# Optimization experiments

Measured on AMD Instinct MI355X. Metric: run time of the kernel, lower is better.

Reference implementation:

```python
import jax, jax.numpy as jnp
from jax import lax

D_MODEL = 1024
BATCH = 8
SEQ = 2048
DEPTH = 2

CTX_LEN = 256
GRID_W = 64
N_MOD = 9
D_FF = 2816
EPS = 1e-6
A_HEADS = 4
A_HEAD_DIM = 128
A_WIDTH = A_HEADS * A_HEAD_DIM
MLSTM_CHUNK = 128
CONV_W = 3
B_GROUPS = 4
B_GROUP_DIM = 128
B_WIDTH = B_GROUPS * B_GROUP_DIM
SGU_CHUNK = 128
EVEN_IN = 4 * A_WIDTH + 4 * A_HEADS + 2 * B_WIDTH
EVEN_MIX = A_WIDTH + B_WIDTH
C_HEADS = 16
C_KV_HEADS = 4
C_GROUP = C_HEADS // C_KV_HEADS
C_HEAD_DIM = 64
WINDOW = 128
ATTN_BLOCK = 128
ODD_QKV = (C_HEADS + 2 * C_KV_HEADS) * C_HEAD_DIM
ROPE_BASE = 10000.0
N_EVEN = (DEPTH + 1) // 2
N_ODD = DEPTH // 2


f32 = jnp.float32


def _rms_norm(t):
    tf = t.astype(f32)
    return (tf * lax.rsqrt(jnp.mean(tf * tf, axis=-1, keepdims=True) + EPS)).astype(t.dtype)


def _modulation(s, w, b):
    m = s @ w + b
    return m.reshape(s.shape[0], N_MOD, 1, D_MODEL)


def _modulate(h, shift, scale):
    return _rms_norm(h) * (1.0 + scale) + shift


def _swiglu(h, w_in, w_out):
    g, u = jnp.split(h @ w_in, 2, axis=-1)
    return (jax.nn.silu(g) * u) @ w_out


def _axial_rope_tables(T):
    rows = T // GRID_W
    row, col = jnp.meshgrid(jnp.arange(rows), jnp.arange(GRID_W), indexing='ij')
    n_freq = C_HEAD_DIM // 4
    inv = ROPE_BASE ** (-jnp.arange(n_freq, dtype=f32) / n_freq)
    ang = jnp.concatenate([row.reshape(-1, 1).astype(f32) * inv,
                           col.reshape(-1, 1).astype(f32) * inv], axis=-1)
    return jnp.cos(ang), jnp.sin(ang)


def _apply_rope(t, cos, sin):
    x1, x2 = t[..., 0::2], t[..., 1::2]
    cs = cos[None, :, None, :].astype(t.dtype)
    sn = sin[None, :, None, :].astype(t.dtype)
    return jnp.stack([x1 * cs - x2 * sn, x1 * sn + x2 * cs], axis=-1).reshape(t.shape)


def _centred_depthwise_conv(x, w):
    C = x.shape[-1]
    return lax.conv_general_dilated(x, w[:, None, :].astype(x.dtype), window_strides=(1,),
                                    padding=[(CONV_W // 2, CONV_W // 2)],
                                    dimension_numbers=('NWC', 'WIO', 'NWC'),
                                    feature_group_count=C)


def _zero_state(B_):
    return (jnp.zeros((B_, A_HEADS, A_HEAD_DIM, A_HEAD_DIM), f32),
            jnp.zeros((B_, A_HEADS, A_HEAD_DIM), f32),
            jnp.zeros((B_, A_HEADS), f32))


def _mlstm_chunkwise(q, k, v, ig, lf, state):
    B_, H, T, d = q.shape
    L = MLSTM_CHUNK
    N = T // L
    q = q.reshape(B_, H, N, L, d)
    k = k.reshape(B_, H, N, L, d)
    v = v.reshape(B_, H, N, L, d)
    ig = ig.reshape(B_, H, N, L)
    b = jnp.cumsum(lf.reshape(B_, H, N, L), axis=-1)
    g = b[..., -1]
    a = g[..., None] - b + ig
    m_loc = jnp.max(a, axis=-1)
    w = jnp.exp(a - m_loc[..., None])
    C_loc = jnp.einsum('bhnl,bhnld,bhnle->bhnde', w, k, v)
    n_loc = jnp.einsum('bhnl,bhnld->bhnd', w, k)

    def step(carry, xs):
        C, n, m = carry
        g_j, m_loc_j, C_loc_j, n_loc_j = xs
        m_new = jnp.maximum(g_j + m, m_loc_j)
        dec = jnp.exp(g_j + m - m_new)
        add = jnp.exp(m_loc_j - m_new)
        C_new = dec[..., None, None] * C + add[..., None, None] * C_loc_j
        n_new = dec[..., None] * n + add[..., None] * n_loc_j
        return (C_new, n_new, m_new), (C, n, m)

    xs = (jnp.moveaxis(g, 2, 0), jnp.moveaxis(m_loc, 2, 0),
          jnp.moveaxis(C_loc, 2, 0), jnp.moveaxis(n_loc, 2, 0))
    final, (C_prev, n_prev, m_prev) = lax.scan(step, state, xs)
    C_prev = jnp.moveaxis(C_prev, 0, 2)
    n_prev = jnp.moveaxis(n_prev, 0, 2)
    m_prev = jnp.moveaxis(m_prev, 0, 2)

    e = b + m_prev[..., None]
    tril = jnp.tril(jnp.ones((L, L), dtype=bool))
    Dm = jnp.where(tril, b[..., :, None] - b[..., None, :] + ig[..., None, :], -jnp.inf)
    m_t = jnp.maximum(e, jnp.max(Dm, axis=-1))
    S = jnp.einsum('bhntd,bhnsd->bhnts', q, k) * jnp.exp(Dm - m_t[..., None])
    inter = jnp.exp(e - m_t)
    num = (jnp.einsum('bhnts,bhnse->bhnte', S, v)
           + inter[..., None] * jnp.einsum('bhntd,bhnde->bhnte', q, C_prev))
    den = jnp.sum(S, axis=-1) + inter * jnp.einsum('bhntd,bhnd->bhnt', q, n_prev)
    h = num / jnp.maximum(jnp.abs(den), jnp.exp(-m_t))[..., None]
    return h.reshape(B_, H, T, d), final


def _flip(ts):
    return tuple(jnp.flip(t, axis=2) for t in ts)


def _even_stream_inputs(n, w_in, conv_w, gate_b):
    B_, T, _ = n.shape
    p = n @ w_in
    qk, v, o, gates, uv = jnp.split(
        p, [2 * A_WIDTH, 3 * A_WIDTH, 4 * A_WIDTH, 4 * A_WIDTH + 4 * A_HEADS], axis=-1)
    q, k = jnp.split(jax.nn.silu(_centred_depthwise_conv(qk, conv_w)), 2, axis=-1)

    def heads(t):
        return t.reshape(B_, T, A_HEADS, A_HEAD_DIM).transpose(0, 2, 1, 3).astype(f32)

    q, k, v = heads(q), heads(k) * (A_HEAD_DIM ** -0.5), heads(v)
    gt = (gates.astype(f32) + gate_b.reshape(-1).astype(f32)).reshape(B_, T, 4, A_HEADS).transpose(2, 0, 3, 1)
    fwd = (gt[0], jax.nn.log_sigmoid(gt[1]))
    bwd = (gt[2], jax.nn.log_sigmoid(gt[3]))
    return (q, k, v), fwd, bwd, o, uv


def _spatial_gating(uv, norm_g, ws, sb):
    u, v = jnp.split(jax.nn.gelu(uv), 2, axis=-1)
    v = _rms_norm(v) * norm_g
    B_, T, _ = v.shape
    vb = v.reshape(B_, T // SGU_CHUNK, SGU_CHUNK, B_GROUPS, B_GROUP_DIM)
    mixed = jnp.einsum('gpq,bnqgc->bnpgc', ws, vb) + sb.T[:, :, None]
    return u * mixed.reshape(B_, T, B_WIDTH)


def _even_output(hsum, o, uv, mnorm, sgu_g, ws, sb, w_out):
    B_, H, T, d = hsum.shape
    hn = hsum * lax.rsqrt(jnp.mean(hsum * hsum, axis=-1, keepdims=True) + EPS) * mnorm[None, :, None, :].astype(f32)
    h_a = jax.nn.sigmoid(o) * hn.transpose(0, 2, 1, 3).reshape(B_, T, A_WIDTH).astype(o.dtype)
    h_b = _spatial_gating(uv, sgu_g, ws, sb)
    return jnp.concatenate([h_a, h_b], axis=-1) @ w_out


def _even_mixer(nx, nc, w_in, w_out, conv_w, gate_b, mnorm, sgu_g, ws, sb, need_ctx):
    qkv_c, fw_c, bw_c, o_c, uv_c = _even_stream_inputs(nc, w_in, conv_w, gate_b)
    qkv_x, fw_x, bw_x, o_x, uv_x = _even_stream_inputs(nx, w_in, conv_w, gate_b)
    zero = _zero_state(nx.shape[0])
    hc_f, st_f = _mlstm_chunkwise(*qkv_c, *fw_c, zero)
    hc_b, st_b = _mlstm_chunkwise(*_flip(qkv_c), *_flip(bw_c), zero)
    hx_f, _ = _mlstm_chunkwise(*qkv_x, *fw_x, st_f)
    hx_b, _ = _mlstm_chunkwise(*_flip(qkv_x), *_flip(bw_x), st_b)
    yx = _even_output(hx_f + jnp.flip(hx_b, axis=2), o_x, uv_x, mnorm, sgu_g, ws, sb, w_out)
    yc = None
    if need_ctx:
        yc = _even_output(hc_f + jnp.flip(hc_b, axis=2), o_c, uv_c, mnorm, sgu_g, ws, sb, w_out)
    return yx, yc


def _softmax_with_sink(sink, *scores):
    ref = scores[0]
    s0 = jnp.broadcast_to(sink[None, :, :, None, None].astype(f32), ref.shape[:-1] + (1,))
    p = jax.nn.softmax(jnp.concatenate([s0] + [s.astype(f32) for s in scores], axis=-1), axis=-1)
    parts = []
    off = 1
    for s in scores:
        parts.append(p[..., off:off + s.shape[-1]])
        off += s.shape[-1]
    return parts


def _window_attention(q, k, v, kc, vc, sink):
    B_, T, _, _ = q.shape
    nb = T // ATTN_BLOCK
    scale = C_HEAD_DIM ** -0.5
    qb = (q * scale).reshape(B_, nb, ATTN_BLOCK, C_KV_HEADS, C_GROUP, C_HEAD_DIM).transpose(1, 0, 2, 3, 4, 5)
    pad = ((0, 0), (ATTN_BLOCK, ATTN_BLOCK), (0, 0), (0, 0))
    kp, vp = jnp.pad(k, pad), jnp.pad(v, pad)
    offs = jnp.arange(ATTN_BLOCK)
    band_offs = jnp.arange(3 * ATTN_BLOCK) - ATTN_BLOCK

    def block(args):
        qj, j = args
        start = j * ATTN_BLOCK
        kj = lax.dynamic_slice_in_dim(kp, start, 3 * ATTN_BLOCK, axis=1)
        vj = lax.dynamic_slice_in_dim(vp, start, 3 * ATTN_BLOCK, axis=1)
        qpos = start + offs
        kpos = start + band_offs
        valid = (jnp.abs(qpos[:, None] - kpos[None, :]) <= WINDOW) & (kpos[None, :] >= 0) & (kpos[None, :] < T)
        s_band = jnp.where(valid, jnp.einsum('bqhgd,bkhd->bhgqk', qj, kj).astype(f32), -jnp.inf)
        s_ctx = jnp.einsum('bqhgd,bkhd->bhgqk', qj, kc)
        p_ctx, p_band = _softmax_with_sink(sink, s_ctx, s_band)
        return (jnp.einsum('bhgqk,bkhd->bqhgd', p_ctx.astype(vc.dtype), vc)
                + jnp.einsum('bhgqk,bkhd->bqhgd', p_band.astype(vj.dtype), vj))

    out = lax.map(block, (qb, jnp.arange(nb)))
    return out.transpose(1, 0, 2, 3, 4, 5).reshape(B_, T, C_HEADS * C_HEAD_DIM)


def _context_attention(qc, kc, vc, sink):
    B_, Tc = qc.shape[:2]
    q = (qc * (C_HEAD_DIM ** -0.5)).reshape(B_, Tc, C_KV_HEADS, C_GROUP, C_HEAD_DIM)
    (p,) = _softmax_with_sink(sink, jnp.einsum('bqhgd,bkhd->bhgqk', q, kc))
    return jnp.einsum('bhgqk,bkhd->bqhgd', p.astype(vc.dtype), vc).reshape(B_, Tc, C_HEADS * C_HEAD_DIM)


def _odd_mixer(nx, nc, w_qkv, w_out, sink, cos, sin, need_ctx):
    B_, T, _ = nx.shape
    Tc = nc.shape[1]
    qdim = C_HEADS * C_HEAD_DIM
    kvdim = C_KV_HEADS * C_HEAD_DIM
    q, k, v = jnp.split(nx @ w_qkv, [qdim, qdim + kvdim], axis=-1)
    q = _apply_rope(q.reshape(B_, T, C_HEADS, C_HEAD_DIM), cos, sin)
    k = _apply_rope(k.reshape(B_, T, C_KV_HEADS, C_HEAD_DIM), cos, sin)
    v = v.reshape(B_, T, C_KV_HEADS, C_HEAD_DIM)
    kc, vc = jnp.split(nc @ w_qkv[:, qdim:], 2, axis=-1)
    kc = kc.reshape(B_, Tc, C_KV_HEADS, C_HEAD_DIM)
    vc = vc.reshape(B_, Tc, C_KV_HEADS, C_HEAD_DIM)
    sink = sink.reshape(C_KV_HEADS, C_GROUP)
    yx = _window_attention(q, k, v, kc, vc, sink) @ w_out
    yc = None
    if need_ctx:
        qc = (nc @ w_qkv[:, :qdim]).reshape(B_, Tc, C_HEADS, C_HEAD_DIM)
        yc = _context_attention(qc, kc, vc, sink) @ w_out
    return yx, yc


def setup_inputs(seed: int = 0) -> dict:
    key = jax.random.key(seed)
    ks = jax.random.split(key, 20)
    D = D_MODEL

    def nrm(k, shape, scale):
        return jax.random.normal(k, shape, jnp.float32) * scale
# ... rest of the reference not shown
```

## Files before the change

### kernel.hip

```cpp
#include <hip/hip_runtime.h>
#include <hip/hip_cooperative_groups.h>
#include <cstdio>
#include <cstdint>
namespace cg = cooperative_groups;
namespace pg8 {
#define PG8_LAS __attribute__((address_space(3)))
typedef unsigned short bf16_t;
typedef short bf16x8 __attribute__((ext_vector_type(8)));
typedef float f32x4 __attribute__((ext_vector_type(4)));
typedef unsigned u32x4 __attribute__((ext_vector_type(4)));
constexpr int BM = 256, BK = 64, HALF = 128, HTB = HALF * BK * 2  , STAGE_BYTES = 8 * HTB, NXCD = 8, WGM = 8;

__host__ __device__ __forceinline__ int lds_byte(int r, int c) { const int st = (r >> 4) * 2 + (c >> 5), rr = r & 15, cc = c & 31, ob = rr * 64 + cc * 2; return st * 1024 + (ob ^ (((ob >> 9) & 1) << 5)); }
__host__ __device__ __forceinline__ void stage_rc(int b, int& R, int& C) { const int st = b / 1024, sb = b % 1024, swz = sb ^ (((sb >> 9) & 1) << 5); R = (st >> 1) * 16 + swz / 64; C = (st & 1) * 32 + (swz % 64) / 2; }
__host__ __device__ __forceinline__ int perm32(int rho) { const int n = rho >> 4, i = rho & 15; return 8 * (i >> 2) + 4 * n + (i & 3); }

struct Unit { int pm, pn, k0, nt; };
struct Gemm { const bf16_t* A; const bf16_t* Bt; int M, N, K; };

struct StaticOrder {
    int nM, nN, nwg, G, c, ntf;
    __host__ __device__ void init(int M, int N, int G_, int c_, int K_) { nM = M / BM; nN = N / BM; nwg = nM * nN; G = G_; c = c_; ntf = K_ / BK; }
    __host__ __device__ __forceinline__ bool next(int i, Unit& u) const {
        const long L = (long)i * G + c; if (L >= nwg) return false;
// ... 366 lines not shown
        r -= n2;
        { const int kb = r / 32, nb = r % 32;
          if (grp == 1) tr_item(KA(even_w_out), 1024, kb * 64, nb * 32, (bf16_t*)(ws + WS_WEOUT), 1024, nb * 32, scr, lane);
          else tr_item(KA(odd_w_out), 1024, kb * 64, nb * 32, (bf16_t*)(ws + WS_WOOUT), 1024, nb * 32, scr, lane); }
    }
}

__device__ __forceinline__ void p0_phase(LAS unsigned char* lds) {
    int tid_ = threadIdx.x; asm volatile("" : "+v"(tid_)); const int tid = tid_, lane = tid & 63, wid = __builtin_amdgcn_readfirstlane(tid >> 6), G = gridDim.x;
    unsigned char* ws = KA(ws);
    {
        LAS float* s = (LAS float*)lds;
        LAS float* red = (LAS float*)(lds + 36864);
        for (int i = tid; i < 9 * 1024; i += NTHREADS) { const float v = (i < 8192) ? KA(c)[i] : KA(c_ctx)[i - 8192]; s[i] = v / (1.f + expf(-v)); }
        __syncthreads();
        float* mod = (float*)(ws + WS_MOD);
        for (int tile = blockIdx.x; tile < 288; tile += G) {
            const int l = tile / 144, cg = tile % 144, n = cg * 64 + lane, kg = wid;
            float acc[9];
#pragma unroll
            for (int bi = 0; bi < 9; ++bi) acc[bi] = 0.f;
            const float* wp = KA(ada_w) + ((size_t)l * 1024 + kg * 128) * 9216 + n;
#pragma unroll 4
            for (int kk = 0; kk < 128; ++kk) {
                const float w = wp[(size_t)kk * 9216];
#pragma unroll
                for (int bi = 0; bi < 9; ++bi) acc[bi] += s[bi * 1024 + kg * 128 + kk] * w;
            }
#pragma unroll
            for (int bi = 0; bi < 9; ++bi) red[(kg * 9 + bi) * 64 + lane] = acc[bi];
            __syncthreads();
            for (int i = tid; i < 576; i += NTHREADS) {
                const int bi = i >> 6, cc = i & 63; float sum = 0.f;
#pragma unroll
                for (int k2 = 0; k2 < 8; ++k2) sum += red[(k2 * 9 + bi) * 64 + cc];
                mod[((size_t)l * 9 + bi) * 9216 + cg * 64 + cc] = sum + KA(ada_b)[l * 9216 + cg * 64 + cc];
            }
            __syncthreads();
        }
    }
    {
        const int gt = blockIdx.x * NTHREADS + tid, GT = G * NTHREADS;
        float* wg = (float*)(ws + WS_WG);
        for (int i = gt; i < 16 * 1024; i += GT) { const int g = i >> 10, k = i & 1023; wg[i] = KA(even_w_in)[(size_t)k * 3088 + 2048 + g]; }
        float* rope = (float*)(ws + WS_ROPE);
        for (int i = gt; i < 64 * 16; i += GT) { const int pos = i >> 4, f = i & 15; const float inv = powf(10000.f, -(float)f / 16.f); const float ang = (float)pos * inv; rope[2 * i] = cosf(ang); rope[2 * i + 1] = sinf(ang); }
    }
    convert_group(lds, 0, blockIdx.x * 8, G * 8);
}

template <bool GATES>
__device__ __forceinline__ void norm_phase(LAS unsigned char* lds, const float* hx, const float* hc, bf16_t* A0, const float* modl, int shift_i, int scale_i, int nrows,
                                           const float* wg, const float* gate_b, float* gates, float* copy_c) {
    int tid_ = threadIdx.x; asm volatile("" : "+v"(tid_)); const int tid = tid_, lane = tid & 63, wid = __builtin_amdgcn_readfirstlane(tid >> 6), G = gridDim.x;
    LAS float* wgs = (LAS float*)lds;
    if (GATES) { for (int i = tid; i < 16 * 1024 / 4; i += NTHREADS) ((LAS f32x4*)wgs)[i] = ((const f32x4*)wg)[i]; __syncthreads(); }
    const int R0 = blockIdx.x * 8 + wid, RS = G * 8;
    f32x4 vn[4], pn[4];
#define NORM_LOAD(R_) do { const bool isx_ = (R_) < MX; const float* src_ = isx_ ? hx + (size_t)(R_) * D : hc + (size_t)((R_) - MX) * D; \
        _Pragma("unroll") for (int j = 0; j < 4; ++j) { vn[j] = *(const f32x4*)(src_ + 256 * j + 4 * lane); \
            pn[j] = (copy_c && !isx_) ? *(const f32x4*)(copy_c + (size_t)((R_) - MX) * D + 256 * j + 4 * lane) : (f32x4){0.f, 0.f, 0.f, 0.f}; } } while (0)
    if (R0 < nrows) NORM_LOAD(R0);
    for (int R = R0; R < nrows; R += RS) {
        const bool isx = R < MX;
        const int bi = isx ? (R >> 11) : 8;
        const float* mb = modl + (size_t)bi * 9216;
        f32x4 v[4]; float ss = 0.f;
#pragma unroll
        for (int j = 0; j < 4; ++j) { v[j] = vn[j] + pn[j];
            if (copy_c && !isx) *(f32x4*)((float*)hc + (size_t)(R - MX) * D + 256 * j + 4 * lane) = v[j];
            ss += (v[j][0] * v[j][0] + v[j][1] * v[j][1]) + (v[j][2] * v[j][2] + v[j][3] * v[j][3]); }
        if (R + RS < nrows) NORM_LOAD(R + RS);
        const float rstd = 1.0f / sqrtf(wave_sum(ss) * (1.f / D) + EPS);
#pragma unroll
        for (int j = 0; j < 4; ++j) {
            const f32x4 sc = *(const f32x4*)(mb + scale_i * 1024 + 256 * j + 4 * lane), sh = *(const f32x4*)(mb + shift_i * 1024 + 256 * j + 4 * lane);
            v[j] = v[j] * rstd * (sc + 1.f) + sh;
            u32x2 w; w.x = pk2(v[j][0], v[j][1]); w.y = pk2(v[j][2], v[j][3]);
            *(u32x2*)(A0 + (size_t)R * D + 256 * j + 4 * lane) = w;
        }
        if (GATES) {
            float mine = 0.f;
#pragma unroll 1
            for (int g = 0; g < 16; ++g) {
                float d = 0.f;
#pragma unroll
                for (int j = 0; j < 4; ++j) { const f32x4 w = *(const LAS f32x4*)(wgs + g * 1024 + 256 * j + 4 * lane); d += (v[j][0] * w[0] + v[j][1] * w[1]) + (v[j][2] * w[2] + v[j][3] * w[3]); }
                d = wave_sum(d);
                if (lane == g) mine = d;
            }
            if (lane < 16) gates[(size_t)R * 16 + lane] = mine + gate_b[lane];
        }
    }
    if (GATES) __syncthreads();
}

__device__ __forceinline__ void qkprep_phase(LAS unsigned char* lds, const bf16_t* P, const float* convw, bf16_t* Qc, bf16_t* Kc, bf16_t* KcT) {
    int tid_ = threadIdx.x; asm volatile("" : "+v"(tid_)); const int tid = tid_;
    constexpr int LD = 136;
    LAS bf16_t* Tt = (LAS bf16_t*)lds;
    LAS float* cw = (LAS float*)(lds + 34816);
    const int seg = tid & 15;
    for (int unit = blockIdx.x; unit < 576; unit += gridDim.x) {
        const int h = unit & 3, gc = unit >> 2, n = gc % 18, b = gc / 18;
        const int sbase = n < 2 ? MX + b * CTXL : b * SEQ, T = n < 2 ? CTXL : SEQ, t0 = n < 2 ? n * 128 : (n - 2) * 128;
        for (int i = tid; i < 768; i += NTHREADS) { const int qk = i / 384, j = (i % 384) >> 7, ch = i & 127; cw[i] = convw[j * 1024 + qk * 512 + h * 128 + ch]; }
        __syncthreads();
#pragma unroll 1
        for (int it = 0; it < 4; ++it) {
            const int l = (tid + NTHREADS * it) >> 4;
            const int tin = t0 + l;
            const size_t R = (size_t)(sbase + tin);
            const bf16_t* pr = P + R * NEV + h * 128 + seg * 8;
            const u32x4 z = (u32x4){0u, 0u, 0u, 0u};
#pragma unroll
            for (int qk = 0; qk < 2; ++qk) {
                const bf16_t* pp = pr + qk * 512;
                const u32x4 c0 = *(const u32x4*)pp; const u32x4 pv = tin > 0 ? *(const u32x4*)(pp - NEV) : z; const u32x4 nx = tin < T - 1 ? *(const u32x4*)(pp + NEV) : z;
                float y[8];
#pragma unroll
                for (int hf = 0; hf < 2; ++hf) {
                    const f32x4 w0 = *(const LAS f32x4*)(cw + (qk * 3 + 0) * 128 + seg * 8 + 4 * hf), w1 = *(const LAS f32x4*)(cw + (qk * 3 + 1) * 128 + seg * 8 + 4 * hf), w2v = *(const LAS f32x4*)(cw + (qk * 3 + 2) * 128 + seg * 8 + 4 * hf);
                    y[4 * hf + 0] = w0[0] * bflo(pv[2 * hf]) + w1[0] * bflo(c0[2 * hf]) + w2v[0] * bflo(nx[2 * hf]);
                    y[4 * hf + 1] = w0[1] * bfhi(pv[2 * hf]) + w1[1] * bfhi(c0[2 * hf]) + w2v[1] * bfhi(nx[2 * hf]);
                    y[4 * hf + 2] = w0[2] * bflo(pv[2 * hf + 1]) + w1[2] * bflo(c0[2 * hf + 1]) + w2v[2] * bflo(nx[2 * hf + 1]);
                    y[4 * hf + 3] = w0[3] * bfhi(pv[2 * hf + 1]) + w1[3] * bfhi(c0[2 * hf + 1]) + w2v[3] * bfhi(nx[2 * hf + 1]);
                }
                const float scl = qk ? 0.08838834764831845f : 1.f;
                u32x4 o;
#pragma unroll
                for (int w2 = 0; w2 < 4; ++w2) o[w2] = pk2(silu_f(y[2 * w2]) * scl, silu_f(y[2 * w2 + 1]) * scl);
                *(u32x4*)((qk ? Kc : Qc) + R * 512 + h * 128 + seg * 8) = o;
                if (qk) {
#pragma unroll
                    for (int w2 = 0; w2 < 4; ++w2) { Tt[(seg * 8 + 2 * w2) * LD + l] = (bf16_t)(o[w2] & 0xffffu); Tt[(seg * 8 + 2 * w2 + 1) * LD + l] = (bf16_t)(o[w2] >> 16); }
                }
            }
        }
        __syncthreads();
#pragma unroll
        for (int it = 0; it < 4; ++it) { const int i = tid + NTHREADS * it; const int d = i >> 4, sg = i & 15;
            *(u32x4*)(KcT + ((size_t)unit * 128 + d) * 128 + sg * 8) = *(const LAS u32x4*)(Tt + d * LD + sg * 8); }
        __syncthreads();
    }
}

__device__ __forceinline__ void mlstm_phase(LAS unsigned char* lds, const bf16_t* P, const float* gates, const bf16_t* Qc, const bf16_t* Kc, const bf16_t* KcT, bf16_t* Hdir) {
    int tid_ = threadIdx.x; asm volatile("" : "+v"(tid_)); const int tid = tid_, lane = tid & 63, wid = __builtin_amdgcn_readfirstlane(tid >> 6), r = lane & 15, q = lane >> 4;
    constexpr int LD = 136, LDB = LD * 2;
    constexpr int OFF_Q = 0, OFF_K = 34816, OFF_KT = 69632, OFF_VT = 104448, OFF_VW = 113152, OFF_CT = 121856, OFF_SC = 130560;
    LAS bf16_t* Qs = (LAS bf16_t*)(lds + OFF_Q); LAS bf16_t* Ks = (LAS bf16_t*)(lds + OFF_K); LAS bf16_t* Kt = (LAS bf16_t*)(lds + OFF_KT);
    LAS bf16_t* Vt = (LAS bf16_t*)(lds + OFF_VT); LAS bf16_t* Vw = (LAS bf16_t*)(lds + OFF_VW); LAS bf16_t* Ct = (LAS bf16_t*)(lds + OFF_CT);
    LAS float* sc = (LAS float*)(lds + OFF_SC);
    LAS float* rowf = sc; LAS float* dmb = sc + 128; LAS float* inter = sc + 256; LAS float* wl = sc + 384; LAS float* en = sc + 512; LAS float* qn = sc + 640; LAS float* nvec = sc + 768; LAS float* misc = sc + 896;
    for (int unit = blockIdx.x; unit < 256; unit += gridDim.x) {
        const int es = unit & 3, dir = (unit >> 2) & 1, h = (unit >> 3) & 3, b = unit >> 5;
        for (int i = tid; i < 32 * LD / 2; i += NTHREADS) ((LAS unsigned*)Ct)[i] = 0u;
        if (tid < 128) nvec[tid] = 0.f;
        f32x4 Cacc[2]; Cacc[0] = (f32x4){0.f, 0.f, 0.f, 0.f}; Cacc[1] = Cacc[0];
        float m_state = 0.f;
        u32x4 pq[4], pvv; float pgi[2], pgf[2];
        const unsigned voffq = (unsigned)(((tid >> 4) * 512 + (tid & 15) * 8) * 2), vofft = (unsigned)(((tid >> 4) * 128 + (tid & 15) * 8) * 2);
#define MLSTM_CHUNK_INFO(ci_, n_, gc_, rb_) do { if ((ci_) < 2) n_ = dir ? 1 - (ci_) : (ci_); else n_ = dir ? 19 - (ci_) : (ci_); gc_ = b * 18 + n_; rb_ = n_ < 2 ? MX + b * CTXL + n_ * 128 : b * SEQ + (n_ - 2) * 128; } while (0)
#define MLSTM_PREFETCH(ci_) do { int n2, gc2, rb2; MLSTM_CHUNK_INFO(ci_, n2, gc2, rb2); \
            const bf16_t* qg = Qc + (size_t)rb2 * 512 + h * 128; (void)gc2; \
            _Pragma("unroll") for (int it = 0; it < 4; ++it) { \
                pq[it] = *(const u32x4*)((const char*)(qg + it * 16384) + voffq); } \
            pvv = *(const u32x4*)(P + (size_t)(rb2 + (tid >> 2)) * NEV + 1024 + h * 128 + es * 32 + (tid & 3) * 8); \
            if (wid == 0) { _Pragma("unroll") for (int hf = 0; hf < 2; ++hf) { const int l = lane + 64 * hf; const int R = rb2 + (dir ? 127 - l : l); \
                pgi[hf] = gates[(size_t)R * 16 + dir * 8 + h]; pgf[hf] = gates[(size_t)R * 16 + dir * 8 + 4 + h]; } } } while (0)
        MLSTM_PREFETCH(0);
        __syncthreads();
        for (int ci = 0; ci < 18; ++ci) {
            int wc_ = wid, dc_ = dir; asm volatile("" : "+s"(wc_), "+s"(dc_)); const int widc = wc_, dirc = dc_;
            int n, gc, rbase;
            MLSTM_CHUNK_INFO(ci, n, gc, rbase);
            if (wid == 0) {
                float ig[2], bc[2];
#pragma unroll
                for (int hf = 0; hf < 2; ++hf) { ig[hf] = pgi[hf]; const float fg = pgf[hf];
                    bc[hf] = fminf(fg, 0.f) - log1pf(expf(-fabsf(fg))); }
#pragma unroll
                for (int off = 1; off < 64; off <<= 1) { const float t0 = __shfl_up(bc[0], off), t1 = __shfl_up(bc[1], off); if (lane >= off) { bc[0] += t0; bc[1] += t1; } }
                bc[1] += __shfl(bc[0], 63);
                const float g = __shfl(bc[1], 63);
                const float d0 = ig[0] - bc[0], d1 = ig[1] - bc[1];
                float p0 = d0, p1 = d1;
#pragma unroll
                for (int off = 1; off < 64; off <<= 1) { const float t0 = __shfl_up(p0, off), t1 = __shfl_up(p1, off); if (lane >= off) { p0 = fmaxf(p0, t0); p1 = fmaxf(p1, t1); } }
                p1 = fmaxf(p1, __shfl(p0, 63));
                const float a0 = g + d0, a1 = g + d1;
                const float mloc = wave_max(fmaxf(a0, a1));
                const float m_new = fmaxf(g + m_state, mloc);
                const float dec = expf(g + m_state - m_new);
                const float mt0 = bc[0] + fmaxf(m_state, p0), mt1 = bc[1] + fmaxf(m_state, p1);
                const int i0 = dir ? 127 - lane : lane, i1 = dir ? 63 - lane : lane + 64;
                rowf[i0] = bc[0] - mt0; rowf[i1] = bc[1] - mt1;
                dmb[i0] = d0; dmb[i1] = d1;
                inter[i0] = expf(bc[0] + m_state - mt0); inter[i1] = expf(bc[1] + m_state - mt1);
                wl[i0] = expf(a0 - m_new); wl[i1] = expf(a1 - m_new);
                en[i0] = expf(-mt0); en[i1] = expf(-mt1);
                if (lane == 0) misc[0] = dec;
                m_state = m_new;
            }
            u32x4 pk[4], pt[4];
            { const bf16_t* kg = Kc + (size_t)rbase * 512 + h * 128; const bf16_t* tg = KcT + (size_t)(gc * 4 + h) * 128 * 128;
#pragma unroll
              for (int it = 0; it < 4; ++it) pk[it] = *(const u32x4*)((const char*)(kg + it * 16384) + voffq);
#pragma unroll
              for (int it = 0; it < 4; ++it) pt[it] = *(const u32x4*)((const char*)(tg + it * 4096) + vofft); }
#pragma unroll
            for (int it = 0; it < 4; ++it) { const int i = tid + NTHREADS * it; const int row = i >> 4, sg = i & 15; *(LAS u32x4*)(Qs + row * LD + sg * 8) = pq[it]; }
#pragma unroll
            for (int it = 0; it < 4; ++it) { const int i = tid + NTHREADS * it; const int row = i >> 4, sg = i & 15; *(LAS u32x4*)(Ks + row * LD + sg * 8) = pk[it]; }
            __syncthreads();
            const float dec = misc[0];
            {
                const int t = tid >> 2, sg = tid & 3;
                const u32x4 vv = pvv;
                const float w = wl[t];
#pragma unroll
                for (int w2 = 0; w2 < 4; ++w2) {
                    Vt[(sg * 8 + 2 * w2) * LD + t] = (bf16_t)(vv[w2] & 0xffffu); Vt[(sg * 8 + 2 * w2 + 1) * LD + t] = (bf16_t)(vv[w2] >> 16);
                    Vw[(sg * 8 + 2 * w2) * LD + t] = f2bf(bflo(vv[w2]) * w); Vw[(sg * 8 + 2 * w2 + 1) * LD + t] = f2bf(bfhi(vv[w2]) * w);
                }
            }
            f32x4 sacc[8];
            {
                bf16x8 af[4];
#pragma unroll
                for (int ks = 0; ks < 4; ++ks) af[ks] = ldsfrag(lds + OFF_Q + (16 * wid + r) * LDB + (32 * ks + 8 * q) * 2);
#pragma unroll
                for (int jb = 0; jb < 8; ++jb) {
                    sacc[jb] = (f32x4){0.f, 0.f, 0.f, 0.f};
                    if (dirc ? (jb >= widc) : (jb <= widc)) {
#pragma unroll
                        for (int ks = 0; ks < 4; ++ks) sacc[jb] = mfma16(af[ks], ldsfrag(lds + OFF_K + (16 * jb + r) * LDB + (32 * ks + 8 * q) * 2), sacc[jb]);
                    }
                }
            }
            {
                const int t = tid >> 2, part = tid & 3; float s = 0.f;
#pragma unroll
                for (int i = 0; i < 4; ++i) {
                    const u32x4 qv = *(const LAS u32x4*)(Qs + t * LD + part * 32 + i * 8);
                    const f32x4 n0 = *(const LAS f32x4*)(nvec + part * 32 + i * 8), n1 = *(const LAS f32x4*)(nvec + part * 32 + i * 8 + 4);
                    s += bflo(qv[0]) * n0[0] + bfhi(qv[0]) * n0[1] + bflo(qv[1]) * n0[2] + bfhi(qv[1]) * n0[3] + bflo(qv[2]) * n1[0] + bfhi(qv[2]) * n1[1] + bflo(qv[3]) * n1[2] + bfhi(qv[3]) * n1[3];
                }
                s += dppf<0xB1>(s); s += dppf<0x4E>(s);
                if (part == 0) qn[t] = s;
            }
#pragma unroll
            for (int it = 0; it < 4; ++it) { const int i = tid + NTHREADS * it; *(LAS u32x4*)(Kt + (i >> 4) * LD + (i & 15) * 8) = pt[it]; }
            __syncthreads();
            LAS bf16_t* Ss = Ks;
            float rs[4] = {0.f, 0.f, 0.f, 0.f};
            {
                const f32x4 rf = *(const LAS f32x4*)(rowf + 16 * wid + 4 * q);
                const int zb = dirc ? ((widc & 1) ? widc - 1 : -1) : ((widc & 1) ? -1 : widc + 1);
#pragma unroll
                for (int jb = 0; jb < 8; ++jb) {
                    if (dirc ? (jb >= widc) : (jb <= widc)) {
                        const int s = 16 * jb + r; const float dm = dmb[s];
#pragma unroll
                        for (int reg = 0; reg < 4; ++reg) { const int t = 16 * wid + 4 * q + reg;
                            const bool ok = dirc ? (s >= t) : (s <= t);
                            const float v = ok ? sacc[jb][reg] * __expf(rf[reg] + dm) : 0.f;
                            rs[reg] += v; Ss[t * LD + s] = f2bf(v); }
                    } else if (jb == zb) {
#pragma unroll
                        for (int reg = 0; reg < 4; ++reg) Ss[(16 * wid + 4 * q + reg) * LD + 16 * jb + r] = 0;
                    }
                }
#pragma unroll
                for (int reg = 0; reg < 4; ++reg) rs[reg] = row16_sum(rs[reg]);
            }
            {
                const int kh = widc >> 1;
                const f32x4 it4 = *(const LAS f32x4*)(inter + 16 * wid + 4 * q), qn4 = *(const LAS f32x4*)(qn + 16 * wid + 4 * q), en4 = *(const LAS f32x4*)(en + 16 * wid + 4 * q);
                bf16x8 qf[4];
#pragma unroll
                for (int ks = 0; ks < 4; ++ks) qf[ks] = ldsfrag(lds + OFF_Q + (16 * wid + r) * LDB + (32 * ks + 8 * q) * 2);
#pragma unroll
                for (int nt = 0; nt < 2; ++nt) {
                    f32x4 a1 = (f32x4){0.f, 0.f, 0.f, 0.f}, a2 = a1;
#pragma unroll
                    for (int ks = 0; ks < 4; ++ks) {
                        if (dirc ? (ks >= kh) : (ks <= kh)) a1 = mfma16(ldsfrag(lds + OFF_K + (16 * wid + r) * LDB + (32 * ks + 8 * q) * 2), ldsfrag(lds + OFF_VT + (16 * nt + r) * LDB + (32 * ks + 8 * q) * 2), a1);
                        a2 = mfma16(qf[ks], ldsfrag(lds + OFF_CT + (16 * nt + r) * LDB + (32 * ks + 8 * q) * 2), a2);
                    }
#pragma unroll
                    for (int reg = 0; reg < 4; ++reg) {
                        const int t = 16 * wid + 4 * q + reg;
                        const float den = rs[reg] + it4[reg] * qn4[reg];
                        const float hv = (a1[reg] + it4[reg] * a2[reg]) / fmaxf(fabsf(den), en4[reg]);
                        Hdir[((size_t)dir * MT + rbase + t) * 512 + h * 128 + es * 32 + 16 * nt + r] = f2bf(hv);
                    }
                }
            }
            asm volatile("" ::: "memory");
            if (ci + 1 < 18) MLSTM_PREFETCH(ci + 1);
            asm volatile("" ::: "memory");
            {
                bf16x8 kf[4];
#pragma unroll
                for (int ks = 0; ks < 4; ++ks) kf[ks] = ldsfrag(lds + OFF_KT + (16 * wid + r) * LDB + (32 * ks + 8 * q) * 2);
#pragma unroll
                for (int nt = 0; nt < 2; ++nt) {
                    Cacc[nt] = Cacc[nt] * dec;
#pragma unroll
                    for (int ks = 0; ks < 4; ++ks) Cacc[nt] = mfma16(kf[ks], ldsfrag(lds + OFF_VW + (16 * nt + r) * LDB + (32 * ks + 8 * q) * 2), Cacc[nt]);
                }
            }
            float nnew;
            {
                const int d = tid >> 2, part = tid & 3; float s = 0.f;
#pragma unroll
                for (int i = 0; i < 4; ++i) {
                    const u32x4 kv = *(const LAS u32x4*)(Kt + d * LD + part * 32 + i * 8);
                    const f32x4 w0 = *(const LAS f32x4*)(wl + part * 32 + i * 8), w1 = *(const LAS f32x4*)(wl + part * 32 + i * 8 + 4);
                    s += bflo(kv[0]) * w0[0] + bfhi(kv[0]) * w0[1] + bflo(kv[1]) * w0[2] + bfhi(kv[1]) * w0[3] + bflo(kv[2]) * w1[0] + bfhi(kv[2]) * w1[1] + bflo(kv[3]) * w1[2] + bfhi(kv[3]) * w1[3];
                }
                s += dppf<0xB1>(s); s += dppf<0x4E>(s);
                nnew = dec * nvec[d] + s;
            }
            __syncthreads();
#pragma unroll
            for (int nt = 0; nt < 2; ++nt) { u32x2 w; w.x = pk2(Cacc[nt][0], Cacc[nt][1]); w.y = pk2(Cacc[nt][2], Cacc[nt][3]); *(LAS u32x2*)(Ct + (16 * nt + r) * LD + 16 * wid + 4 * q) = w; }
            if ((tid & 3) == 0) nvec[tid >> 2] = nnew;
        }
        __syncthreads();
    }
}

__device__ __forceinline__ void sgu_phase(LAS unsigned char* lds, const bf16_t* P, const float* sgu_norm, const float* sgu_ws, const float* sgu_b, bf16_t* A1) {
    int tid_ = threadIdx.x; asm volatile("" : "+v"(tid_)); const int tid = tid_, lane = tid & 63, wid = __builtin_amdgcn_readfirstlane(tid >> 6), r = lane & 15, q = lane >> 4;
    constexpr int LD = 136, LDB = LD * 2, OFF_W = 0, OFF_V = 34816, OFF_R = 69632;
    LAS bf16_t* Ws = (LAS bf16_t*)(lds + OFF_W); LAS bf16_t* Vt = (LAS bf16_t*)(lds + OFF_V); LAS float* rstd = (LAS float*)(lds + OFF_R);
    for (int unit = (int)gridDim.x - 1 - (int)blockIdx.x; unit < 144; unit += gridDim.x) {
        const int n = unit % 18, b = unit / 18;
        const int rbase = n < 2 ? MX + b * CTXL + n * 128 : b * SEQ + (n - 2) * 128;
        {
            const int tok = tid >> 2, part = tid & 3; float ss = 0.f;
            const bf16_t* pv = P + (size_t)(rbase + tok) * NEV + 2560 + part * 128;
#pragma unroll 4
            for (int i = 0; i < 16; ++i) { const u32x4 w = *(const u32x4*)(pv + i * 8);
#pragma unroll
                for (int k = 0; k < 4; ++k) { const float a0 = gelu_tanh(bflo(w[k])), a1 = gelu_tanh(bfhi(w[k])); ss += a0 * a0 + a1 * a1; } }
            ss += dppf<0xB1>(ss); ss += dppf<0x4E>(ss);
            if (part == 0) rstd[tok] = 1.0f / sqrtf(ss * (1.f / 512.f) + EPS);
        }
#pragma unroll 1
        for (int g = 0; g < 4; ++g) {
#pragma unroll
            for (int it = 0; it < 4; ++it) { const int i = tid + NTHREADS * it; const int p = i >> 4, sg = i & 15;
                const float* wp = sgu_ws + ((size_t)g * 128 + p) * 128 + sg * 8; const f32x4 w0 = *(const f32x4*)wp, w1 = *(const f32x4*)(wp + 4);
                u32x4 o; o.x = pk2(w0[0], w0[1]); o.y = pk2(w0[2], w0[3]); o.z = pk2(w1[0], w1[1]); o.w = pk2(w1[2], w1[3]);
                *(LAS u32x4*)(Ws + p * LD + sg * 8) = o; }
            if (g == 0) __syncthreads();
#pragma unroll
            for (int it = 0; it < 4; ++it) { const int i = tid + NTHREADS * it; const int tq = i >> 4, sg = i & 15;
                const u32x4 w = *(const u32x4*)(P + (size_t)(rbase + tq) * NEV + 2560 + g * 128 + sg * 8);
                const float rq = rstd[tq];
                const f32x4 g0 = *(const f32x4*)(sgu_norm + g * 128 + sg * 8), g1 = *(const f32x4*)(sgu_norm + g * 128 + sg * 8 + 4);
                Vt[(sg * 8 + 0) * LD + tq] = f2bf(gelu_tanh(bflo(w[0])) * rq * g0[0]); Vt[(sg * 8 + 1) * LD + tq] = f2bf(gelu_tanh(bfhi(w[0])) * rq * g0[1]);
                Vt[(sg * 8 + 2) * LD + tq] = f2bf(gelu_tanh(bflo(w[1])) * rq * g0[2]); Vt[(sg * 8 + 3) * LD + tq] = f2bf(gelu_tanh(bfhi(w[1])) * rq * g0[3]);
                Vt[(sg * 8 + 4) * LD + tq] = f2bf(gelu_tanh(bflo(w[2])) * rq * g1[0]); Vt[(sg * 8 + 5) * LD + tq] = f2bf(gelu_tanh(bfhi(w[2])) * rq * g1[1]);
                Vt[(sg * 8 + 6) * LD + tq] = f2bf(gelu_tanh(bflo(w[3])) * rq * g1[2]); Vt[(sg * 8 + 7) * LD + tq] = f2bf(gelu_tanh(bfhi(w[3])) * rq * g1[3]); }
            __syncthreads();
            {
                bf16x8 wf[4];
#pragma unroll
                for (int ks = 0; ks < 4; ++ks) wf[ks] = ldsfrag(lds + OFF_W + (16 * wid + r) * LDB + (32 * ks + 8 * q) * 2);
                const float sbp = sgu_b[g * 128 + 16 * wid + r];
                const size_t R = (size_t)(rbase + 16 * wid + r);
#pragma unroll
                for (int jb = 0; jb < 8; ++jb) {
                    f32x4 acc = (f32x4){0.f, 0.f, 0.f, 0.f};
#pragma unroll
                    for (int ks = 0; ks < 4; ++ks) acc = mfma16(ldsfrag(lds + OFF_V + (16 * jb + r) * LDB + (32 * ks + 8 * q) * 2), wf[ks], acc);
                    const u32x2 uu = *(const u32x2*)(P + R * NEV + 2048 + g * 128 + 16 * jb + 4 * q);
                    u32x2 w; w.x = pk2(gelu_tanh(bflo(uu.x)) * (acc[0] + sbp), gelu_tanh(bfhi(uu.x)) * (acc[1] + sbp)); w.y = pk2(gelu_tanh(bflo(uu.y)) * (acc[2] + sbp), gelu_tanh(bfhi(uu.y)) * (acc[3] + sbp));
                    *(u32x2*)(A1 + R * D + 512 + g * 128 + 16 * jb + 4 * q) = w;
                }
            }
            __syncthreads();
        }
    }
}

__device__ __forceinline__ void combine_phase(const bf16_t* Hdir, const bf16_t* P, const float* mnorm, bf16_t* A1) {
    int tid_ = threadIdx.x; asm volatile("" : "+v"(tid_)); const int tid = tid_, lane = tid & 63, wid = __builtin_amdgcn_readfirstlane(tid >> 6);
    for (int R = blockIdx.x * 8 + wid; R < MT; R += gridDim.x * 8) {
        const int col = lane * 8;
        const u32x4 h0 = *(const u32x4*)(Hdir + (size_t)R * 512 + col), h1 = *(const u32x4*)(Hdir + ((size_t)MT + R) * 512 + col);
        float a[8];
#pragma unroll
        for (int k = 0; k < 4; ++k) { a[2 * k] = bflo(h0[k]) + bflo(h1[k]); a[2 * k + 1] = bfhi(h0[k]) + bfhi(h1[k]); }
        float ss = 0.f;
#pragma unroll
        for (int k = 0; k < 8; ++k) ss += a[k] * a[k];
        ss = row16_sum(ss);
        const float rstd = 1.0f / sqrtf(ss * (1.f / 128.f) + EPS);
        const f32x4 m0 = *(const f32x4*)(mnorm + col), m1 = *(const f32x4*)(mnorm + col + 4);
        const u32x4 ov = *(const u32x4*)(P + (size_t)R * NEV + 1536 + col);
        u32x4 w;
        w.x = pk2(sigmoid_f(bflo(ov[0])) * a[0] * rstd * m0[0], sigmoid_f(bfhi(ov[0])) * a[1] * rstd * m0[1]);
// ... 347 lines not shown
```

Before: 2.271 ms.

## Software-pipeline mLSTM gate scalar computation one chunk ahead with double-buffered LDS

Moves the per-chunk gate scan (log-sigmoid cumsum, prefix max, stabilizer exps) out of the serial head of each chunk iteration. It now runs for chunk ci+1 after the second barrier of chunk ci, on a wave chosen by direction, and writes into a double-buffered scalar area in LDS. Gate loads are prefetched two chunks ahead. This is meant to hide the single-wave scalar work behind the other waves' MFMA work. The cost is more LDS scratch and extra registers on the scalar wave, and the buffer reuse has to be ordered correctly by the existing barriers.

```diff
diff --git a/kernel.hip b/kernel.hip
--- a/kernel.hip
+++ b/kernel.hip
@@ -542,7 +542,7 @@
     LAS bf16_t* Qs = (LAS bf16_t*)(lds + OFF_Q); LAS bf16_t* Ks = (LAS bf16_t*)(lds + OFF_K); LAS bf16_t* Kt = (LAS bf16_t*)(lds + OFF_KT);
     LAS bf16_t* Vt = (LAS bf16_t*)(lds + OFF_VT); LAS bf16_t* Vw = (LAS bf16_t*)(lds + OFF_VW); LAS bf16_t* Ct = (LAS bf16_t*)(lds + OFF_CT);
     LAS float* sc = (LAS float*)(lds + OFF_SC);
-    LAS float* rowf = sc; LAS float* dmb = sc + 128; LAS float* inter = sc + 256; LAS float* wl = sc + 384; LAS float* en = sc + 512; LAS float* qn = sc + 640; LAS float* nvec = sc + 768; LAS float* misc = sc + 896;
+    LAS float* qn = sc + 1536; LAS float* nvec = sc + 1664;
     for (int unit = blockIdx.x; unit < 256; unit += gridDim.x) {
         const int es = unit & 3, dir = (unit >> 2) & 1, h = (unit >> 3) & 3, b = unit >> 5;
         for (int i = tid; i < 32 * LD / 2; i += NTHREADS) ((LAS unsigned*)Ct)[i] = 0u;
@@ -556,43 +556,43 @@
             const bf16_t* qg = Qc + (size_t)rb2 * 512 + h * 128; (void)gc2; \
             _Pragma("unroll") for (int it = 0; it < 4; ++it) { \
                 pq[it] = *(const u32x4*)((const char*)(qg + it * 16384) + voffq); } \
-            pvv = *(const u32x4*)(P + (size_t)(rb2 + (tid >> 2)) * NEV + 1024 + h * 128 + es * 32 + (tid & 3) * 8); \
-            if (wid == 0) { _Pragma("unroll") for (int hf = 0; hf < 2; ++hf) { const int l = lane + 64 * hf; const int R = rb2 + (dir ? 127 - l : l); \
-                pgi[hf] = gates[(size_t)R * 16 + dir * 8 + h]; pgf[hf] = gates[(size_t)R * 16 + dir * 8 + 4 + h]; } } } while (0)
+            pvv = *(const u32x4*)(P + (size_t)(rb2 + (tid >> 2)) * NEV + 1024 + h * 128 + es * 32 + (tid & 3) * 8); } while (0)
+#define MLSTM_LOAD_GATES(ci_) do { int n3, gc3, rb3; MLSTM_CHUNK_INFO(ci_, n3, gc3, rb3); (void)gc3; \
+            _Pragma("unroll") for (int hf = 0; hf < 2; ++hf) { const int l = lane + 64 * hf; const int R = rb3 + (dir ? 127 - l : l); \
+                pgi[hf] = gates[(size_t)R * 16 + dir * 8 + h]; pgf[hf] = gates[(size_t)R * 16 + dir * 8 + 4 + h]; } } while (0)
+#define MLSTM_SCALARS(D_) do { LAS float* rowf_ = (D_); LAS float* dmb_ = (D_) + 128; LAS float* inter_ = (D_) + 256; LAS float* wl_ = (D_) + 384; LAS float* en_ = (D_) + 512; LAS float* misc_ = (D_) + 640; \
+            float ig[2], bc[2]; \
+            _Pragma("unroll") for (int hf = 0; hf < 2; ++hf) { ig[hf] = pgi[hf]; const float fg = pgf[hf]; bc[hf] = fminf(fg, 0.f) - log1pf(expf(-fabsf(fg))); } \
+            _Pragma("unroll") for (int off = 1; off < 64; off <<= 1) { const float t0 = __shfl_up(bc[0], off), t1 = __shfl_up(bc[1], off); if (lane >= off) { bc[0] += t0; bc[1] += t1; } } \
+            bc[1] += __shfl(bc[0], 63); \
+            const float g_ = __shfl(bc[1], 63); \
+            const float d0 = ig[0] - bc[0], d1 = ig[1] - bc[1]; \
+            float p0 = d0, p1 = d1; \
+            _Pragma("unroll") for (int off = 1; off < 64; off <<= 1) { const float t0 = __shfl_up(p0, off), t1 = __shfl_up(p1, off); if (lane >= off) { p0 = fmaxf(p0, t0); p1 = fmaxf(p1, t1); } } \
+            p1 = fmaxf(p1, __shfl(p0, 63)); \
+            const float a0 = g_ + d0, a1 = g_ + d1; \
+            const float mloc = wave_max(fmaxf(a0, a1)); \
+            const float m_new = fmaxf(g_ + m_state, mloc); \
+            const float dec_ = expf(g_ + m_state - m_new); \
+            const float mt0 = bc[0] + fmaxf(m_state, p0), mt1 = bc[1] + fmaxf(m_state, p1); \
+            const int i0 = dir ? 127 - lane : lane, i1 = dir ? 63 - lane : lane + 64; \
+            rowf_[i0] = bc[0] - mt0; rowf_[i1] = bc[1] - mt1; \
+            dmb_[i0] = d0; dmb_[i1] = d1; \
+            inter_[i0] = expf(bc[0] + m_state - mt0); inter_[i1] = expf(bc[1] + m_state - mt1); \
+            wl_[i0] = expf(a0 - m_new); wl_[i1] = expf(a1 - m_new); \
+            en_[i0] = expf(-mt0); en_[i1] = expf(-mt1); \
+            if (lane == 0) misc_[0] = dec_; \
+            m_state = m_new; } while (0)
+        const bool swave = wid == (dir ? 7 : 0);
+        if (swave) { MLSTM_LOAD_GATES(0); MLSTM_SCALARS(sc); MLSTM_LOAD_GATES(1); }
         MLSTM_PREFETCH(0);
         __syncthreads();
         for (int ci = 0; ci < 18; ++ci) {
             int wc_ = wid, dc_ = dir; asm volatile("" : "+s"(wc_), "+s"(dc_)); const int widc = wc_, dirc = dc_;
             int n, gc, rbase;
             MLSTM_CHUNK_INFO(ci, n, gc, rbase);
-            if (wid == 0) {
-                float ig[2], bc[2];
-#pragma unroll
-                for (int hf = 0; hf < 2; ++hf) { ig[hf] = pgi[hf]; const float fg = pgf[hf];
-                    bc[hf] = fminf(fg, 0.f) - log1pf(expf(-fabsf(fg))); }
-#pragma unroll
-                for (int off = 1; off < 64; off <<= 1) { const float t0 = __shfl_up(bc[0], off), t1 = __shfl_up(bc[1], off); if (lane >= off) { bc[0] += t0; bc[1] += t1; } }
-                bc[1] += __shfl(bc[0], 63);
-                const float g = __shfl(bc[1], 63);
-                const float d0 = ig[0] - bc[0], d1 = ig[1] - bc[1];
-                float p0 = d0, p1 = d1;
-#pragma unroll
-                for (int off = 1; off < 64; off <<= 1) { const float t0 = __shfl_up(p0, off), t1 = __shfl_up(p1, off); if (lane >= off) { p0 = fmaxf(p0, t0); p1 = fmaxf(p1, t1); } }
-                p1 = fmaxf(p1, __shfl(p0, 63));
-                const float a0 = g + d0, a1 = g + d1;
-                const float mloc = wave_max(fmaxf(a0, a1));
-                const float m_new = fmaxf(g + m_state, mloc);
-                const float dec = expf(g + m_state - m_new);
-                const float mt0 = bc[0] + fmaxf(m_state, p0), mt1 = bc[1] + fmaxf(m_state, p1);
-                const int i0 = dir ? 127 - lane : lane, i1 = dir ? 63 - lane : lane + 64;
-                rowf[i0] = bc[0] - mt0; rowf[i1] = bc[1] - mt1;
-                dmb[i0] = d0; dmb[i1] = d1;
-                inter[i0] = expf(bc[0] + m_state - mt0); inter[i1] = expf(bc[1] + m_state - mt1);
-                wl[i0] = expf(a0 - m_new); wl[i1] = expf(a1 - m_new);
-                en[i0] = expf(-mt0); en[i1] = expf(-mt1);
-                if (lane == 0) misc[0] = dec;
-                m_state = m_new;
-            }
+            LAS float* scb = sc + (ci & 1) * 768;
+            LAS float* rowf = scb; LAS float* dmb = scb + 128; LAS float* inter = scb + 256; LAS float* wl = scb + 384; LAS float* en = scb + 512; LAS float* misc = scb + 640;
             u32x4 pk[4], pt[4];
             { const bf16_t* kg = Kc + (size_t)rbase * 512 + h * 128; const bf16_t* tg = KcT + (size_t)(gc * 4 + h) * 128 * 128;
 #pragma unroll
@@ -643,6 +643,7 @@
 #pragma unroll
             for (int it = 0; it < 4; ++it) { const int i = tid + NTHREADS * it; *(LAS u32x4*)(Kt + (i >> 4) * LD + (i & 15) * 8) = pt[it]; }
             __syncthreads();
+            if (swave && ci + 1 < 18) { MLSTM_SCALARS(sc + ((ci + 1) & 1) * 768); if (ci + 2 < 18) MLSTM_LOAD_GATES(ci + 2); }
             LAS bf16_t* Ss = Ks;
             float rs[4] = {0.f, 0.f, 0.f, 0.f};
             {
```

Measured after the change: 2.264 ms. Within noise of the previous version (-0.3%).
